# Kernel optimization log

Measured on AMD Instinct MI355X. Metric: run time of the kernel, lower is better.

The kernel has to match this reference:

```python
"""One inference step of a hybrid decoder layer stack (Hymba-style parallel head groups).

Each layer: RMSNorm -> single combined input projection whose columns are partitioned
between two parallel head groups reading the same normalised input:
  A) Griffin RG-LRU recurrent group (12 heads x 128): gelu gate branch * RG-LRU(conv4(x_a))
  B) short gated convolution group (8 channel groups x 128): B * conv3(C * v)
Each group output gets a per-head RMSNorm; the outputs are concatenated and sent through
ONE output projection, added to the residual. Then RMSNorm -> gated MLP whose gate branch
passes a causal depthwise width-3 convolution before GeLU (ConvFFN), residual add.
A final RMSNorm closes the trunk. 16 learned meta tokens are prepended to prompt sequences.

Inputs:
  x_prompt        (BATCH, SEQ, D_MODEL)
  x_sample        (DEC_BATCH, DEC_SEQ, D_MODEL)
  state_lru_h     (DEPTH, DEC_BATCH, D_A)              RG-LRU hidden state
  state_lru_conv  (DEPTH, DEC_BATCH, CONV_A-1, D_A)    last 3 pre-conv rows of RG-LRU branch
  state_sconv     (DEPTH, DEC_BATCH, CONV_B-1, D_B)    last 2 rows of C*v (short-conv input)
  state_ffn_conv  (DEPTH, DEC_BATCH, CONV_F-1, D_FF)   last 2 up-projected gate rows of ConvFFN
  meta_tokens     (N_META, D_MODEL)
  per-layer weights stacked on a leading DEPTH axis, g_final (D_MODEL,)

Output tuple:
  y_prompt            (BATCH, SEQ, D_MODEL)
  y_sample            (DEC_BATCH, DEC_SEQ, D_MODEL)
  new_p_lru_h         (DEPTH, BATCH, D_A)
  new_p_lru_conv      (DEPTH, BATCH, CONV_A-1, D_A)
  new_p_sconv         (DEPTH, BATCH, CONV_B-1, D_B)
  new_p_ffn_conv      (DEPTH, BATCH, CONV_F-1, D_FF)
  new_s_lru_h         (DEPTH, DEC_BATCH, D_A)
  new_s_lru_conv      (DEPTH, DEC_BATCH, CONV_A-1, D_A)
  new_s_sconv         (DEPTH, DEC_BATCH, CONV_B-1, D_B)
  new_s_ffn_conv      (DEPTH, DEC_BATCH, CONV_F-1, D_FF)
"""
import jax, jax.numpy as jnp
from jax import lax

D_MODEL = 2048
BATCH = 4
SEQ = 2048
DEPTH = 1
DEC_BATCH = 128
DEC_SEQ = 8

N_META = 16
D_A = 1536
LRU_BLOCK = 128
N_LRU_BLOCKS = D_A // LRU_BLOCK
CONV_A = 4
LRU_C = 8.0
D_B = 1024
N_SC_GROUPS = 8
CONV_B = 3
D_MIX = D_A + D_B
D_IN = 2 * D_A + 3 * D_B
D_FF = 3 * D_MODEL
CONV_F = 3
EPS = 1e-6


def rmsnorm(x, g):
    xf = x.astype(jnp.float32)
    ms = jnp.mean(xf * xf, axis=-1, keepdims=True)
    return (xf * lax.rsqrt(ms + EPS) * g.astype(jnp.float32)).astype(x.dtype)


def group_rmsnorm(y, g, n_groups):
    shp = y.shape
    yf = y.astype(jnp.float32).reshape(shp[:-1] + (n_groups, shp[-1] // n_groups))
    ms = jnp.mean(yf * yf, axis=-1, keepdims=True)
    yn = (yf * lax.rsqrt(ms + EPS)).reshape(shp)
    return (yn * g.astype(jnp.float32)).astype(y.dtype)


def causal_dwconv(x, buf, w):
    width = w.shape[0]
    t_len = x.shape[1]
    xp = jnp.concatenate([buf.astype(x.dtype), x], axis=1)
    w = w.astype(x.dtype)
    y = xp[:, 0:t_len] * w[0]
    for k in range(1, width):
        y = y + xp[:, k:k + t_len] * w[k]
    return y, xp[:, t_len:]


def rg_lru(x, h0, w_gate_a, b_gate_a, w_gate_x, b_gate_x, lam):
    bsz, t_len, _ = x.shape
    xf = x.astype(jnp.float32)
    xb = xf.reshape(bsz, t_len, N_LRU_BLOCKS, LRU_BLOCK)
    r = jax.nn.sigmoid(jnp.einsum("btnk,nkj->btnj", xb, w_gate_a.astype(jnp.float32)).reshape(bsz, t_len, D_A)
                       + b_gate_a.astype(jnp.float32))
    i = jax.nn.sigmoid(jnp.einsum("btnk,nkj->btnj", xb, w_gate_x.astype(jnp.float32)).reshape(bsz, t_len, D_A)
                       + b_gate_x.astype(jnp.float32))
    log_a = -LRU_C * r * jax.nn.softplus(-lam.astype(jnp.float32))
    a = jnp.exp(log_a)
    u = jnp.sqrt(-jnp.expm1(2.0 * log_a)) * (i * xf)

    def step(h, au):
        a_t, u_t = au
        h = a_t * h + u_t
        return h, h

    h_last, hs = lax.scan(step, h0.astype(jnp.float32),
                          (jnp.swapaxes(a, 0, 1), jnp.swapaxes(u, 0, 1)))
    return jnp.swapaxes(hs, 0, 1), h_last


def hybrid_layer(x, st_h, st_rconv, st_sconv, st_fconv,
                 g_mix, w_in, conv_a_w, conv_a_b, w_gate_a, b_gate_a, w_gate_x, b_gate_x,
                 lru_lambda, conv_b_w, g_out_a, g_out_b, w_o, g_ffn, w_up, conv_f_w,
                 conv_f_b, w_down):
    xn = rmsnorm(x, g_mix)
    z = jnp.einsum("btd,de->bte", xn, w_in)
    xa, ga, gb, gc, vb = jnp.split(z, [D_A, 2 * D_A, 2 * D_A + D_B, 2 * D_A + 2 * D_B], axis=-1)
    xa_c, new_rconv = causal_dwconv(xa, st_rconv, conv_a_w)
    xa_c = xa_c + conv_a_b
    hs, new_h = rg_lru(xa_c, st_h, w_gate_a, b_gate_a, w_gate_x, b_gate_x, lru_lambda)
    y_a = jax.nn.gelu(ga) * hs.astype(x.dtype)
    u = gc * vb
    uc, new_sconv = causal_dwconv(u, st_sconv, conv_b_w)
    y_b = gb * uc
    y_mix = jnp.concatenate([group_rmsnorm(y_a, g_out_a, N_LRU_BLOCKS),
                             group_rmsnorm(y_b, g_out_b, N_SC_GROUPS)], axis=-1)
    x = x + jnp.einsum("bte,ed->btd", y_mix, w_o)
    xn2 = rmsnorm(x, g_ffn)
    up = jnp.einsum("btd,df->btf", xn2, w_up)
    gate, val = jnp.split(up, [D_FF], axis=-1)
    gate_c, new_fconv = causal_dwconv(gate, st_fconv, conv_f_w)
    hid = jax.nn.gelu(gate_c + conv_f_b) * val
    x = x + jnp.einsum("btf,fd->btd", hid, w_down)
    return x, new_h, new_rconv, new_sconv, new_fconv


def setup_inputs(seed: int = 0) -> dict:
    key = jax.random.key(seed)
    ks = jax.random.split(key, 32)
    f32 = jnp.float32
    L = DEPTH

    def nrm(k, shape, scale):
        return jax.random.normal(k, shape, f32) * scale

    a0 = jax.random.uniform(ks[15], (L, D_A), f32, 0.9, 0.999)
    return {
        "x_prompt": nrm(ks[0], (BATCH, SEQ, D_MODEL), 1.0),
        "x_sample": nrm(ks[1], (DEC_BATCH, DEC_SEQ, D_MODEL), 1.0),
        "state_lru_h": nrm(ks[2], (L, DEC_BATCH, D_A), 0.5),
        "state_lru_conv": nrm(ks[3], (L, DEC_BATCH, CONV_A - 1, D_A), 1.0),
        "state_sconv": nrm(ks[4], (L, DEC_BATCH, CONV_B - 1, D_B), 1.0),
        "state_ffn_conv": nrm(ks[5], (L, DEC_BATCH, CONV_F - 1, D_FF), 1.0),
        "meta_tokens": nrm(ks[6], (N_META, D_MODEL), 1.0),
        "g_mix": 1.0 + nrm(ks[7], (L, D_MODEL), 0.02),
        "w_in": nrm(ks[8], (L, D_MODEL, D_IN), D_MODEL ** -0.5),
        "conv_a_w": nrm(ks[9], (L, CONV_A, D_A), CONV_A ** -0.5),
        "conv_a_b": nrm(ks[10], (L, D_A), 0.02),
        "w_gate_a": nrm(ks[11], (L, N_LRU_BLOCKS, LRU_BLOCK, LRU_BLOCK), LRU_BLOCK ** -0.5),
        "b_gate_a": nrm(ks[12], (L, D_A), 0.02),
        "w_gate_x": nrm(ks[13], (L, N_LRU_BLOCKS, LRU_BLOCK, LRU_BLOCK), LRU_BLOCK ** -0.5),
        "b_gate_x": nrm(ks[14], (L, D_A), 0.02),
        "lru_lambda": jnp.log(a0) - jnp.log1p(-a0),
        "conv_b_w": nrm(ks[16], (L, CONV_B, D_B), CONV_B ** -0.5),
        "g_out_a": 1.0 + nrm(ks[17], (L, D_A), 0.02),
        "g_out_b": 1.0 + nrm(ks[18], (L, D_B), 0.02),
        "w_o": nrm(ks[19], (L, D_MIX, D_MODEL), D_MIX ** -0.5),
        "g_ffn": 1.0 + nrm(ks[20], (L, D_MODEL), 0.02),
        "w_up": nrm(ks[21], (L, D_MODEL, 2 * D_FF), D_MODEL ** -0.5),
        "conv_f_w": nrm(ks[22], (L, CONV_F, D_FF), CONV_F ** -0.5),
        "conv_f_b": nrm(ks[23], (L, D_FF), 0.02),
        "w_down": nrm(ks[24], (L, D_FF, D_MODEL), D_FF ** -0.5),
        "g_final": 1.0 + nrm(ks[25], (D_MODEL,), 0.02),
    }


def reference(x_prompt, x_sample, state_lru_h, state_lru_conv, state_sconv, state_ffn_conv,
              meta_tokens, g_mix, w_in, conv_a_w, conv_a_b, w_gate_a, b_gate_a, w_gate_x,
              b_gate_x, lru_lambda, conv_b_w, g_out_a, g_out_b, w_o, g_ffn, w_up, conv_f_w,
              conv_f_b, w_down, g_final):
    dt = x_prompt.dtype
    meta = jnp.broadcast_to(meta_tokens.astype(dt)[None], (BATCH, N_META, D_MODEL))
    xp = jnp.concatenate([meta, x_prompt], axis=1)
    xs = x_sample
    zero_h = jnp.zeros((BATCH, D_A), jnp.float32)
    zero_rconv = jnp.zeros((BATCH, CONV_A - 1, D_A), dt)
    zero_sconv = jnp.zeros((BATCH, CONV_B - 1, D_B), dt)
    zero_fconv = jnp.zeros((BATCH, CONV_F - 1, D_FF), dt)

    p_h, p_rc, p_sc, p_fc = [], [], [], []
    s_h, s_rc, s_sc, s_fc = [], [], [], []
    for l in range(DEPTH):
        lw = (g_mix[l], w_in[l], conv_a_w[l], conv_a_b[l], w_gate_a[l], b_gate_a[l],
              w_gate_x[l], b_gate_x[l], lru_lambda[l], conv_b_w[l], g_out_a[l], g_out_b[l],
              w_o[l], g_ffn[l], w_up[l], conv_f_w[l], conv_f_b[l], w_down[l])
        xp, h1, rc1, sc1, fc1 = hybrid_layer(xp, zero_h, zero_rconv, zero_sconv, zero_fconv, *lw)
        xs, h2, rc2, sc2, fc2 = hybrid_layer(xs, state_lru_h[l], state_lru_conv[l],
                                             state_sconv[l], state_ffn_conv[l], *lw)
        p_h.append(h1); p_rc.append(rc1); p_sc.append(sc1); p_fc.append(fc1)
        s_h.append(h2); s_rc.append(rc2); s_sc.append(sc2); s_fc.append(fc2)

    y_prompt = rmsnorm(xp, g_final)[:, N_META:]
    y_sample = rmsnorm(xs, g_final)
    return (y_prompt, y_sample,
            jnp.stack(p_h), jnp.stack(p_rc), jnp.stack(p_sc), jnp.stack(p_fc),
            jnp.stack(s_h), jnp.stack(s_rc), jnp.stack(s_sc), jnp.stack(s_fc))
```

## Files before the change

### kernel.hip

```cpp
#include <hip/hip_runtime.h>
#include <cstdio>

#ifndef REP_MASK
#define REP_MASK 0x00
#endif
#ifndef MK_N_LAUNCHES
#define MK_N_LAUNCHES 1
#endif

#define LAS __attribute__((address_space(3)))
#define CAS __attribute__((address_space(4)))
typedef unsigned short bf16_t;
typedef short bf16x8 __attribute__((ext_vector_type(8)));
typedef float f32x4 __attribute__((ext_vector_type(4)));
typedef unsigned u32x4 __attribute__((ext_vector_type(4)));
typedef unsigned u32x2 __attribute__((ext_vector_type(2)));

constexpr int D = 2048, NMETA = 16, SEQ = 2048, TP = SEQ + NMETA, NB = 4, MPR = NB * TP;
constexpr int NS = 128, TS = 8, MSR = NS * TS, M = MPR + MSR;
constexpr int MP = 9472;
constexpr int DA = 1536, DB = 1024, DIN = 6144, DMIX = 2560, DFF = 6144, NH = 12;
constexpr float EPS = 1e-6f;
constexpr int NCH = 33;
constexpr size_t O_YP = 0, O_YS = O_YP + (size_t)NB * SEQ * D, O_PH = O_YS + (size_t)MSR * D, O_PRC = O_PH + NB * DA,
// ... 10 lines not shown
constexpr size_t WS_WG = WS_WDN + (size_t)D * DFF * 2;
constexpr size_t WS_XB = WS_WG + (size_t)2 * NH * 128 * 128 * 2;
constexpr size_t XB_ROWS = 9600;
constexpr size_t WS_Z = WS_XB + XB_ROWS * D * 2;
constexpr size_t WS_YM = WS_Z + (size_t)MP * DIN * 2;
constexpr size_t WS_RS1 = WS_YM + (size_t)MP * DMIX * 2;
constexpr size_t WS_SSQ = WS_RS1 + (size_t)MP * 4;
constexpr size_t WS_TOT = WS_SSQ + (size_t)MP * 32 * 4;
constexpr size_t WS_END = WS_TOT + (size_t)NB * NCH * DA * 2 * 4;

struct Params;
typedef const CAS Params& PRef;
struct Params {
    const float *x_prompt, *x_sample, *st_h, *st_rc, *st_sc, *st_fc, *meta, *g_mix, *w_in, *conv_a_w, *conv_a_b, *w_gate_a, *b_gate_a,
        *w_gate_x, *b_gate_x, *lam, *conv_b_w, *g_out_a, *g_out_b, *w_o, *g_ffn, *w_up, *conv_f_w, *conv_f_b, *w_down, *g_final;
    float* out; unsigned char* ws; int ph_lo, ph_hi;
};

__device__ __forceinline__ unsigned cvt_pk_bf16(float lo, float hi) { unsigned r; asm volatile("v_cvt_pk_bf16_f32 %0, %1, %2" : "=v"(r) : "v"(lo), "v"(hi)); return r; }
__device__ __forceinline__ float bf_lo(unsigned w) { return __builtin_bit_cast(float, w << 16); }
__device__ __forceinline__ float bf_hi(unsigned w) { return __builtin_bit_cast(float, w & 0xffff0000u); }
__device__ __forceinline__ void unpack8(const u32x4 w, float (&f)[8]) { f[0] = bf_lo(w.x); f[1] = bf_hi(w.x); f[2] = bf_lo(w.y); f[3] = bf_hi(w.y); f[4] = bf_lo(w.z); f[5] = bf_hi(w.z); f[6] = bf_lo(w.w); f[7] = bf_hi(w.w); }
__device__ __forceinline__ u32x4 pack8(const float (&f)[8]) { u32x4 w; w.x = cvt_pk_bf16(f[0], f[1]); w.y = cvt_pk_bf16(f[2], f[3]); w.z = cvt_pk_bf16(f[4], f[5]); w.w = cvt_pk_bf16(f[6], f[7]); return w; }
__device__ __forceinline__ float wave_sum(float v) {
#pragma unroll
    for (int o = 1; o < 64; o <<= 1) v += __shfl_xor(v, o);
    return v;
}
__device__ __forceinline__ float sum16(float v) {
    v += __shfl_xor(v, 1); v += __shfl_xor(v, 2); v += __shfl_xor(v, 4); v += __shfl_xor(v, 8); return v;
}
__device__ __forceinline__ float sigmoidf_(float x) { return __builtin_amdgcn_rcpf(1.0f + __expf(-x)); }
__device__ __forceinline__ float gelu_tanh(float x) {
    const float t = x * (1.0f + 0.044715f * x * x) * (-2.0f * 0.7978845608028654f * 1.4426950408889634f);
    return x * __builtin_amdgcn_rcpf(1.0f + __builtin_amdgcn_exp2f(t));
}
__device__ __forceinline__ int opaque_tid() { int t = threadIdx.x; asm volatile("" : "+v"(t)); return t; }
template <int CTRL> __device__ __forceinline__ float dppf(float old, float src) {
    return __builtin_bit_cast(float, __builtin_amdgcn_update_dpp(__builtin_bit_cast(int, old), __builtin_bit_cast(int, src), CTRL, 0xF, 0xF, false));
}
__device__ __forceinline__ void row_decode(int r, int& is_s, int& seq, int& t) {
    if (r < MPR) { seq = (r >= TP) + (r >= 2 * TP) + (r >= 3 * TP); t = r - seq * TP; is_s = 0; }
    else { const int q = r - MPR; seq = q >> 3; t = q & 7; is_s = 1; }
}
__device__ __forceinline__ const float* x_row_ptr(const float* xp, const float* xs, const float* meta, int r) {
    int is_s, seq, t; row_decode(r, is_s, seq, t);
    if (is_s) return xs + (size_t)(r - MPR) * D;
    return t < NMETA ? meta + (size_t)t * D : xp + ((size_t)seq * SEQ + (t - NMETA)) * D;
}
__device__ __forceinline__ float* y_row_ptr(float* out, int r) {
    if (r >= M) return nullptr;
    int is_s, seq, t; row_decode(r, is_s, seq, t);
    if (is_s) return out + O_YS + (size_t)(r - MPR) * D;
    return t < NMETA ? nullptr : out + O_YP + ((size_t)seq * SEQ + (t - NMETA)) * D;
}

namespace pg8 {
constexpr int BM = 256, BK = 64, HALF = 128, HTB = HALF * BK * 2, STAGE_BYTES = 8 * HTB, NXCD = 8, WGM = 2;
__host__ __device__ __forceinline__ int lds_byte(int r, int c) { const int st = (r >> 4) * 2 + (c >> 5), rr = r & 15, cc = c & 31, ob = rr * 64 + cc * 2; return st * 1024 + (ob ^ (((ob >> 9) & 1) << 5)); }
__host__ __device__ __forceinline__ void stage_rc(int b, int& R, int& C) { const int st = b / 1024, sb = b % 1024, swz = sb ^ (((sb >> 9) & 1) << 5); R = (st >> 1) * 16 + swz / 64; C = (st & 1) * 32 + (swz % 64) / 2; }
struct Unit { int pm, pn, kb, nk, piece, lu, idx; };
struct Gemm { const bf16_t* A; const bf16_t* Bt; int nM, nN, K; size_t a_tstep, a_hstep; };
struct StaticOrder {
    int nM, nN, nwg, G, c, nt, split, nfull, nleft, limit = 1 << 20, first = 0;
    __device__ __forceinline__ void init(int nM_, int nN_, int G_, int c_, int nt_, int split_) { nM = nM_; nN = nN_; nwg = nM * nN; G = G_; c = c_; nt = nt_; nfull = (nwg / G) * G; nleft = nwg - nfull;
        split = (split_ > 1 && nleft > 0 && nleft * split_ <= G && (nt / split_) * split_ == nt && ((nt / split_) & 1) == 0) ? split_ : 1; }
    __device__ __forceinline__ void map(int L, Unit& u) const {
        int wgid = L; { const int q = nwg / NXCD, r = nwg % NXCD, xcd = wgid % NXCD, off = wgid / NXCD; wgid = (xcd < r ? xcd * (q + 1) : r * (q + 1) + (xcd - r) * q) + off; }
        const int nig = WGM * nN, gid = wgid / nig, rem = wgid - gid * nig, fm = gid * WGM, glast = nM % WGM;
        if (nM - fm >= WGM || glast == 0) { u.pm = fm + (rem & (WGM - 1)); u.pn = rem / WGM; }
        else { u.pm = fm + rem % glast; u.pn = rem / glast; }
    }
    __device__ __forceinline__ bool next(int i, Unit& u) const {
        u.kb = 0; u.nk = nt; u.piece = -1; u.lu = 0; u.idx = i;
        i += first; if (i >= limit) return false;
        const long L = (long)i * G + c;
        if (L < nfull || split == 1) { if (L >= nwg) return false; map((int)L, u); return true; }
        if (L >= nfull + G || c >= nleft * split) return false;
        u.lu = c % nleft; u.piece = c / nleft; u.nk = nt / split; u.kb = u.piece * u.nk; map(nfull + u.lu, u); return true;
    }
};

template <int P, int A, int Mi>
__device__ __forceinline__ void reduce_rowgroup(f32x4 (&acc)[2][2][4][2], const float* slab0, int tid) {
    const float* sp = slab0 + (size_t)((A * 4 + Mi) * 4) * 8192 + tid * 4;
#pragma unroll
    for (int b = 0; b < 2; ++b)
#pragma unroll
        for (int n = 0; n < 2; ++n) {
            f32x4 sum = (f32x4){0.f, 0.f, 0.f, 0.f};
#pragma unroll
            for (int src = 0; src < 4; ++src) { if (src == P) sum += acc[A][b][Mi][n]; else sum += *(const f32x4*)(sp + (size_t)src * 8192 + (b * 2 + n) * 2048); }
            acc[A][b][Mi][n] = sum;
        }
}
template <class Epi, bool FFNMAP, bool ALIGN_EPI, bool SP2>
__device__ __forceinline__ void gemm_phase(LAS unsigned char* lds, const Gemm g, const StaticOrder& S, const Epi& E, float* slabs, unsigned* tickets, bool dry = false) {
    int tid = threadIdx.x; asm volatile("" : "+v"(tid));
    const int wid = __builtin_amdgcn_readfirstlane(tid >> 6), lane = tid & 63, wr = wid >> 2, wc = wid & 3, fr = lane & 15, fq = lane >> 4;
    const int K = g.K;
    unsigned voffA[2], voffB[2];
#pragma unroll
    for (int i = 0; i < 2; ++i) { int R, C; stage_rc(tid * 16 + i * 8192, R, C); const int Ra = FFNMAP ? (126 * (R >> 6) + 4 * (R & 15) + ((R >> 4) & 3)) : R;
        voffA[i] = (unsigned)(Ra * K + C) * 2u; voffB[i] = (unsigned)(R * K + C) * 2u; }
    const size_t kstep = (size_t)(BK * 2);
    const size_t hstepA = g.a_hstep, tstepA = g.a_tstep;
    const size_t hstepB = (size_t)HALF * K * 2, tstepB = 2 * hstepB;
    const unsigned ldsw = (unsigned)wid * 1024u;
    const int aoff = lds_byte(wr * 64 + fr, fq * 8), boff = lds_byte(wc * 32 + fr, fq * 8);
#define PG8_SA(b, h) (((b) * 2 + (h)) * HTB)
#define PG8_SB(b, h) ((4 + (b) * 2 + (h)) * HTB)
#define PG8_STAGE(bufoff, gbase, voff) do { _Pragma("unroll") for (int _i = 0; _i < 2; ++_i) \
        __builtin_amdgcn_global_load_lds((const unsigned*)((const char*)(gbase) + (voff)[_i]), (LAS unsigned*)(lds + (bufoff) + ldsw + _i * 8192), 16, 0, 0); } while (0)
#define PG8_LDA(dst, b, h) do { _Pragma("unroll") for (int m = 0; m < 4; ++m) _Pragma("unroll") for (int k = 0; k < 2; ++k) dst[m][k] = *(const LAS bf16x8*)(lds + PG8_SA(b, h) + aoff + m * 2048 + k * 1024); } while (0)
#define PG8_LDB(dst, b, h) do { _Pragma("unroll") for (int n = 0; n < 2; ++n) _Pragma("unroll") for (int k = 0; k < 2; ++k) dst[n][k] = *(const LAS bf16x8*)(lds + PG8_SB(b, h) + boff + n * 2048 + k * 1024); } while (0)
#define PG8_MMA(ai, bj, At, Bt) do { __builtin_amdgcn_s_setprio(1); _Pragma("unroll") for (int m = 0; m < 4; ++m) _Pragma("unroll") for (int n = 0; n < 2; ++n) _Pragma("unroll") for (int k = 0; k < 2; ++k) \
        acc[ai][bj][m][n] = __builtin_amdgcn_mfma_f32_16x16x32_bf16(Bt[n][k], At[m][k], acc[ai][bj][m][n], 0, 0, 0); __builtin_amdgcn_s_setprio(0); } while (0)
#define PG8_WAIT_V(n) asm volatile("s_waitcnt vmcnt(" #n ")" ::: "memory")
#define PG8_WAIT_L(n) asm volatile("s_waitcnt lgkmcnt(" #n ")" ::: "memory")
#define PG8_BAR __builtin_amdgcn_s_barrier()
#define PG8_SCHED __builtin_amdgcn_sched_barrier(0)
    Unit cur, nxt; int ui = 0;
    if (!S.next(0, cur)) return;
    f32x4 acc[2][2][4][2];
#pragma unroll
    for (int a = 0; a < 2; ++a)
#pragma unroll
// ... 43 lines not shown
            PG8_LDA(At, 0, 1); PG8_STAGE(PG8_SA(0, 0), a2, voffA);
            PG8_BAR; PG8_WAIT_L(0); PG8_MMA(1, 0, At, B0); PG8_BAR; PG8_SCHED;
            PG8_STAGE(PG8_SB(0, 1), b2 + hstepB, voffB);
            PG8_WAIT_V(6); PG8_BAR; PG8_MMA(1, 1, At, B1); PG8_BAR;
            PG8_LDB(B0, 1, 0); PG8_SCHED; PG8_LDA(At, 1, 0); PG8_STAGE(PG8_SA(0, 1), a2 + hstepA, voffA);
            PG8_WAIT_L(8); PG8_BAR; PG8_WAIT_L(0); PG8_MMA(0, 0, At, B0); PG8_BAR; PG8_SCHED;
            PG8_LDB(B1, 1, 1); PG8_STAGE(PG8_SB(1, 0), b3, voffB);
            PG8_BAR; PG8_WAIT_L(0); PG8_MMA(0, 1, At, B1); PG8_BAR;
            PG8_LDA(At, 1, 1); PG8_STAGE(PG8_SA(1, 0), a3, voffA);
            PG8_BAR; PG8_WAIT_L(0); PG8_MMA(1, 0, At, B0); PG8_BAR; PG8_SCHED;
            PG8_STAGE(PG8_SB(1, 1), b3 + hstepB, voffB);
            PG8_WAIT_V(6); PG8_BAR; PG8_MMA(1, 1, At, B1); PG8_BAR;
            }
        }
        if constexpr (ALIGN_EPI) { if (wr == 0) PG8_BAR; }
        if (cur.piece < 0 && !dry) E(acc, cur, wr, wc, fr, fq);
        if (!has_next) break;
#pragma unroll
        for (int a = 0; a < 2; ++a)
#pragma unroll
            for (int b = 0; b < 2; ++b)
#pragma unroll
                for (int m = 0; m < 4; ++m)
#pragma unroll
                    for (int n = 0; n < 2; ++n) acc[a][b][m][n] = (f32x4){0.f, 0.f, 0.f, 0.f};
        cur = nxt; cA = nA; cB = nB; ++ui;
        if constexpr (ALIGN_EPI) { if (wr == 1) PG8_BAR; }
    }
    PG8_WAIT_V(0);
    if constexpr (!ALIGN_EPI) { if (wr == 0) PG8_BAR; }
    PG8_BAR;
    if constexpr (Epi::SPLIT) {
    if (cur.piece >= 0 && !dry) {
        float* slab0 = slabs + (size_t)cur.lu * (8 * 4 * 8192);
        {
            const __amdgpu_buffer_rsrc_t rs = __builtin_amdgcn_make_buffer_rsrc((void*)slab0, (short)0, 8 * 4 * 32768, 0x00020000);
#pragma unroll
            for (int a = 0; a < 2; ++a)
#pragma unroll
                for (int m = 0; m < 4; ++m) {
                    const int gq = a * 4 + m;
                    if ((gq >> 1) != cur.piece) {
#pragma unroll
                        for (int b = 0; b < 2; ++b)
#pragma unroll
                            for (int n = 0; n < 2; ++n) __builtin_amdgcn_raw_buffer_store_b128(__builtin_bit_cast(u32x4, acc[a][b][m][n]), rs, (gq * 4 + cur.piece) * 32768 + (b * 2 + n) * 8192 + tid * 16, 0, 16);
                    }
                }
        }
        asm volatile("s_waitcnt vmcnt(0)" ::: "memory");
        __syncthreads();
        if (tid == 0) {
            __hip_atomic_fetch_add(tickets + 64 * cur.lu, 1u, __ATOMIC_RELAXED, __HIP_MEMORY_SCOPE_AGENT);
            unsigned sp = 0;
            while (__hip_atomic_load(tickets + 64 * cur.lu, __ATOMIC_RELAXED, __HIP_MEMORY_SCOPE_AGENT) < 4u) { __builtin_amdgcn_s_sleep(2); if (++sp > (1u << 20)) break; }
            __builtin_amdgcn_fence(__ATOMIC_ACQUIRE, "agent"); asm volatile("s_waitcnt vmcnt(0)" ::: "memory");
        }
        __syncthreads();
        switch (cur.piece) {
            case 0: reduce_rowgroup<0, 0, 0>(acc, slab0, tid); reduce_rowgroup<0, 0, 1>(acc, slab0, tid); break;
            case 1: reduce_rowgroup<1, 0, 2>(acc, slab0, tid); reduce_rowgroup<1, 0, 3>(acc, slab0, tid); break;
            case 2: reduce_rowgroup<2, 1, 0>(acc, slab0, tid); reduce_rowgroup<2, 1, 1>(acc, slab0, tid); break;
            default: reduce_rowgroup<3, 1, 2>(acc, slab0, tid); reduce_rowgroup<3, 1, 3>(acc, slab0, tid); break;
        }
        E(acc, cur, wr, wc, fr, fq, 3u << (2 * cur.piece));
    }
    }
#undef PG8_SA
#undef PG8_SB
#undef PG8_STAGE
#undef PG8_LDA
#undef PG8_LDB
#undef PG8_MMA
#undef PG8_WAIT_V
#undef PG8_WAIT_L
#undef PG8_BAR
#undef PG8_SCHED
}
}
// ... 111 lines not shown
    __device__ __forceinline__ void body(Acc& acc, const pg8::Unit& u, int wr, int wc, int fr, int fq, int gbase, int f0,
                                         const f32x4 (&wv)[4][2]) const {
#pragma unroll
        for (int ai = 0; ai < 2; ++ai) {
            f32x4 s3[2], s2[2];
#pragma unroll
            for (int n = 0; n < 2; ++n)
#pragma unroll
                for (int e = 0; e < 4; ++e) {
                    const float o3 = ai == 0 ? 0.f : dppf<0x121>(0.f, acc[0][0][3][n][e]), o2 = ai == 0 ? 0.f : dppf<0x121>(0.f, acc[0][0][2][n][e]);
                    s3[n][e] = dppf<0x111>(o3, acc[ai][0][3][n][e]); s2[n][e] = dppf<0x111>(o2, acc[ai][0][2][n][e]);
                }
#pragma unroll
            for (int m = 0; m < 4; ++m) {
                const int j = 64 * ai + 4 * fr + m, r = gbase + j;
                const f32x4 c0 = acc[ai][0][m][0], c1 = acc[ai][0][m][1];
                f32x4 p1a = m == 0 ? s3[0] : acc[ai][0][m == 0 ? 0 : m - 1][0], p1b = m == 0 ? s3[1] : acc[ai][0][m == 0 ? 0 : m - 1][1];
                f32x4 p2a = m == 0 ? s2[0] : (m == 1 ? s3[0] : acc[ai][0][m < 2 ? 0 : m - 2][0]), p2b = m == 0 ? s2[1] : (m == 1 ? s3[1] : acc[ai][0][m < 2 ? 0 : m - 2][1]);
                bool valid = j >= 2;
                int is_s = 0, seq = 0, t = 2;
                if constexpr (!PLAIN) {
                    valid = valid && (r < M);
                    row_decode(valid ? r : 0, is_s, seq, t);
                    if (valid && t < 2) {
                        f32x4 s0a = (f32x4){0.f, 0.f, 0.f, 0.f}, s0b = s0a, s1a = s0a, s1b = s0a;
                        if (is_s) { const float* sp = st_fc + (size_t)seq * 2 * DFF + f0; s0a = *(const f32x4*)sp; s0b = *(const f32x4*)(sp + 4); s1a = *(const f32x4*)(sp + DFF); s1b = *(const f32x4*)(sp + DFF + 4); }
                        if (t == 0) { p1a = s1a; p1b = s1b; p2a = s0a; p2b = s0b; } else { p2a = s1a; p2b = s1b; }
                    }
                }
                const f32x4 ga = wv[0][0] * p2a + wv[1][0] * p1a + wv[2][0] * c0 + wv[3][0], gb = wv[0][1] * p2b + wv[1][1] * p1b + wv[2][1] * c1 + wv[3][1];
                const f32x4 va = acc[ai][1][m][0], vb = acc[ai][1][m][1];
                if (valid) {
                    u32x4 w;
                    w.x = cvt_pk_bf16(gelu_tanh(ga[0]) * va[0], gelu_tanh(ga[1]) * va[1]); w.y = cvt_pk_bf16(gelu_tanh(ga[2]) * va[2], gelu_tanh(ga[3]) * va[3]);
                    w.z = cvt_pk_bf16(gelu_tanh(gb[0]) * vb[0], gelu_tanh(gb[1]) * vb[1]); w.w = cvt_pk_bf16(gelu_tanh(gb[2]) * vb[2], gelu_tanh(gb[3]) * vb[3]);
                    *(u32x4*)(hid + (size_t)r * DFF + f0) = w;
                    if constexpr (!PLAIN) {
                        const int T = is_s ? TS : TP;
                        if (t >= T - 2) { float* so = out + (is_s ? O_SFC : O_PFC) + ((size_t)seq * 2 + (t - (T - 2))) * DFF + f0; *(f32x4*)so = c0; *(f32x4*)(so + 4) = c1; }
                    }
                }
            }
            __builtin_amdgcn_sched_barrier(0);
        }
    }
    __device__ __forceinline__ void operator()(Acc& acc, const pg8::Unit& u, int wr, int wc, int fr, int fq) const {
        asm volatile("" : "+v"(fr), "+v"(fq));
        const int gbase = 252 * u.pm - 2 + 126 * wr;
        const int f0 = 128 * u.pn + 32 * wc + 8 * fq;
        const LAS float* wt = wtab + u.idx * 512 + 32 * wc + 8 * fq;
        f32x4 wv[4][2];
#pragma unroll
        for (int k = 0; k < 4; ++k) { wv[k][0] = *(const LAS f32x4*)(wt + 128 * k); wv[k][1] = *(const LAS f32x4*)(wt + 128 * k + 4); }
        const LAS float* rt = rstab + u.idx * 256 + wr * 128 + 4 * fr;
#pragma unroll
        for (int ai = 0; ai < 2; ++ai) {
            const f32x4 rs4 = *(const LAS f32x4*)(rt + 64 * ai);
#pragma unroll
            for (int m = 0; m < 4; ++m)
#pragma unroll
                for (int bj = 0; bj < 2; ++bj)
#pragma unroll
                    for (int n = 0; n < 2; ++n) acc[ai][bj][m][n] *= rs4[m];
        }
        const int lo = gbase, hi = gbase + 127;
        bool plain = hi < MPR && lo >= 0;
#pragma unroll
        for (int b2 = 0; b2 < NB; ++b2) { const int s0 = b2 * TP; if (lo <= s0 + 1 && hi >= s0) plain = false; if (lo <= s0 + TP - 1 && hi >= s0 + TP - 2) plain = false; }
// ... 228 lines not shown
        const int t8 = fr & 7, sq = (r - MPR) >> 3;
        u32x4 x4[4], g4[4];
#pragma unroll
        for (int ks = 0; ks < 4; ++ks) { x4[ks] = xnext[ks]; if constexpr (PASS == 2) g4[ks] = *(const u32x4*)(z + (size_t)r * DIN + DA + gch + 32 * ks); }
        { const int rn_ = (blk + 1 < nblk) ? r + 16 : r;
#pragma unroll
          for (int ks = 0; ks < 4; ++ks) xnext[ks] = *(const u32x4*)(z + (size_t)rn_ * DIN + gch + 32 * ks); }
        float xc[4][8];
        bf16x8 bfrag[4];
#pragma unroll
        for (int ks = 0; ks < 4; ++ks) {
            float xf[8]; unpack8(x4[ks], xf);
            const f32x4 w0a = *(const LAS f32x4*)(CT + 0 * 128 + 32 * ks), w0b = *(const LAS f32x4*)(CT + 0 * 128 + 32 * ks + 4);
            const f32x4 w1a = *(const LAS f32x4*)(CT + 1 * 128 + 32 * ks), w1b = *(const LAS f32x4*)(CT + 1 * 128 + 32 * ks + 4);
            const f32x4 w2a = *(const LAS f32x4*)(CT + 2 * 128 + 32 * ks), w2b = *(const LAS f32x4*)(CT + 2 * 128 + 32 * ks + 4);
            const f32x4 w3a = *(const LAS f32x4*)(CT + 3 * 128 + 32 * ks), w3b = *(const LAS f32x4*)(CT + 3 * 128 + 32 * ks + 4);
            const f32x4 cba = *(const LAS f32x4*)(CT + 4 * 128 + 32 * ks), cbb = *(const LAS f32x4*)(CT + 4 * 128 + 32 * ks + 4);
            if constexpr (IS_S) {
                const float* sp = p.st_rc + (size_t)sq * 3 * DA + gch + 32 * ks;
                const f32x4 b0a = *(const f32x4*)sp, b0b = *(const f32x4*)(sp + 4), b1a = *(const f32x4*)(sp + DA), b1b = *(const f32x4*)(sp + DA + 4), b2a = *(const f32x4*)(sp + 2 * DA), b2b = *(const f32x4*)(sp + 2 * DA + 4);
#pragma unroll
                for (int e = 0; e < 8; ++e) {
                    const float bb0 = e < 4 ? b0a[e & 3] : b0b[e & 3], bb1 = e < 4 ? b1a[e & 3] : b1b[e & 3], bb2 = e < 4 ? b2a[e & 3] : b2b[e & 3];
                    const float s1 = dppf<0x111>(0.f, xf[e]), s2 = dppf<0x112>(0.f, xf[e]), s3 = dppf<0x113>(0.f, xf[e]);
                    const float x1 = t8 >= 1 ? s1 : bb2;
                    const float x2 = t8 >= 2 ? s2 : (t8 == 1 ? bb2 : bb1);
                    const float x3 = t8 >= 3 ? s3 : (t8 == 2 ? bb2 : (t8 == 1 ? bb1 : bb0));
                    const float w0 = e < 4 ? w0a[e & 3] : w0b[e & 3], w1 = e < 4 ? w1a[e & 3] : w1b[e & 3], w2 = e < 4 ? w2a[e & 3] : w2b[e & 3], w3 = e < 4 ? w3a[e & 3] : w3b[e & 3];
                    xc[ks][e] = (e < 4 ? cba[e & 3] : cbb[e & 3]) + w3 * xf[e] + w2 * x1 + w1 * x2 + w0 * x3;
                }
            } else {
                float pf[8]; unpack8(prevx[ks], pf);
#pragma unroll
                for (int e = 0; e < 8; ++e) {
                    const float x1 = dppf<0x111>(dppf<0x121>(0.f, pf[e]), xf[e]);
                    const float x2 = dppf<0x112>(dppf<0x122>(0.f, pf[e]), xf[e]);
                    const float x3 = dppf<0x113>(dppf<0x123>(0.f, pf[e]), xf[e]);
                    const float w0 = e < 4 ? w0a[e & 3] : w0b[e & 3], w1 = e < 4 ? w1a[e & 3] : w1b[e & 3], w2 = e < 4 ? w2a[e & 3] : w2b[e & 3], w3 = e < 4 ? w3a[e & 3] : w3b[e & 3];
                    xc[ks][e] = (e < 4 ? cba[e & 3] : cbb[e & 3]) + w3 * xf[e] + w2 * x1 + w1 * x2 + w0 * x3;
                }
                prevx[ks] = x4[ks];
            }
            bfrag[ks] = __builtin_bit_cast(bf16x8, pack8(xc[ks]));
        }
        f32x4 aa[8], ax[8];
#pragma unroll
        for (int nb = 0; nb < 8; ++nb) { aa[nb] = (f32x4){0.f, 0.f, 0.f, 0.f}; ax[nb] = (f32x4){0.f, 0.f, 0.f, 0.f}; }
#pragma unroll
        for (int ks = 0; ks < 4; ++ks)
#pragma unroll
            for (int nb = 0; nb < 8; ++nb) {
                const bf16x8 wa = *(const LAS bf16x8*)(lds + L_WA + (16 * nb + fr) * LW_STRIDE + (32 * ks + 8 * fq) * 2);
                const bf16x8 wx = *(const LAS bf16x8*)(lds + L_WX + (16 * nb + fr) * LW_STRIDE + (32 * ks + 8 * fq) * 2);
                aa[nb] = __builtin_amdgcn_mfma_f32_16x16x32_bf16(wa, bfrag[ks], aa[nb], 0, 0, 0);
                ax[nb] = __builtin_amdgcn_mfma_f32_16x16x32_bf16(wx, bfrag[ks], ax[nb], 0, 0, 0);
            }
        float y[4][8]; float ss = 0.f;
#pragma unroll
        for (int ks = 0; ks < 4; ++ks) {
            const f32x4 bga0 = *(const LAS f32x4*)(CT + 5 * 128 + 32 * ks), bga1 = *(const LAS f32x4*)(CT + 5 * 128 + 32 * ks + 4);
            const f32x4 bgx0 = *(const LAS f32x4*)(CT + 6 * 128 + 32 * ks), bgx1 = *(const LAS f32x4*)(CT + 6 * 128 + 32 * ks + 4);
            const f32x4 sp0 = *(const LAS f32x4*)(CT + 7 * 128 + 32 * ks), sp1 = *(const LAS f32x4*)(CT + 7 * 128 + 32 * ks + 4);
            float gav[8];
            if constexpr (PASS == 2) unpack8(g4[ks], gav);
            f32x4 h0a, h0b;
            if constexpr (IS_S) { const float* hp = p.st_h + (size_t)sq * DA + gch + 32 * ks; h0a = *(const f32x4*)hp; h0b = *(const f32x4*)(hp + 4); }
            float hv[8], Pv[8], Sv[8];
#pragma unroll
            for (int e = 0; e < 8; ++e) {
                const int nb = 2 * ks + (e >> 2), rg = e & 3;
                const float rr = __builtin_amdgcn_rcpf(1.0f + __builtin_amdgcn_exp2f(__builtin_fmaf(aa[nb][rg], -1.4426950408889634f, e < 4 ? bga0[rg] : bga1[rg])));
                const float ii = __builtin_amdgcn_rcpf(1.0f + __builtin_amdgcn_exp2f(__builtin_fmaf(ax[nb][rg], -1.4426950408889634f, e < 4 ? bgx0[rg] : bgx1[rg])));
                const float a = __builtin_amdgcn_exp2f(rr * (e < 4 ? sp0[rg] : sp1[rg]));
                const float om = __builtin_fmaf(-a, a, 1.0f);
                Pv[e] = a; Sv[e] = __builtin_amdgcn_sqrtf(om > 0.f ? om : 0.f) * (ii * xc[ks][e]);
            }
            if constexpr (IS_S) {
#pragma unroll
                for (int e = 0; e < 8; ++e) { scan8(Pv[e], Sv[e], t8); hv[e] = __builtin_fmaf(Pv[e], e < 4 ? h0a[e & 3] : h0b[e & 3], Sv[e]); }
            } else {
#pragma unroll
                for (int e = 0; e < 8; e += 2) scan16x2(Pv[e], Sv[e], Pv[e + 1], Sv[e + 1]);
#pragma unroll
                for (int e = 0; e < 8; ++e) {
                    hv[e] = __builtin_fmaf(Pv[e], hin[ks][e], Sv[e]);
                    hin[ks][e] = bcast15(hv[e], lane);
                    if constexpr (PASS == 1) Pt[ks][e] *= bcast15(Pv[e], lane);
                }
            }
            if constexpr (PASS == 2) {
#pragma unroll
                for (int e = 0; e < 8; ++e) { y[ks][e] = gelu_tanh(gav[e]) * hv[e]; ss += y[ks][e] * y[ks][e]; }
            }
            if constexpr (PASS == 2) {
                if (IS_S ? (t8 == 7) : (seg == LRU_NSEG - 1 && fr == 15)) {
                    float* ho = p.out + (IS_S ? O_SH + (size_t)sq * DA : O_PH + (size_t)b * DA) + gch + 32 * ks;
                    *(f32x4*)ho = (f32x4){hv[0], hv[1], hv[2], hv[3]}; *(f32x4*)(ho + 4) = (f32x4){hv[4], hv[5], hv[6], hv[7]};
                }
            }
        }
        if constexpr (PASS == 2) {
            ss += __shfl_xor(ss, 16); ss += __shfl_xor(ss, 32);
            const float rn = __builtin_amdgcn_rsqf(ss * (1.0f / 128.0f) + EPS);
#pragma unroll
            for (int ks = 0; ks < 4; ++ks) {
                const f32x4 g0 = *(const LAS f32x4*)(CT + 8 * 128 + 32 * ks), g1 = *(const LAS f32x4*)(CT + 8 * 128 + 32 * ks + 4);
                float o[8];
#pragma unroll
                for (int e = 0; e < 8; ++e) o[e] = y[ks][e] * rn * (e < 4 ? g0[e & 3] : g1[e & 3]);
                *(u32x4*)(ym + (size_t)r * DMIX + gch + 32 * ks) = pack8(o);
            }
        }
    }
    if constexpr (PASS == 1 && !IS_S) {
        if (fr == 0) {
            float* tp = tot + ((size_t)(b * LRU_NSEG + seg) * 2) * DA + gch;
#pragma unroll
            for (int ks = 0; ks < 4; ++ks) {
                *(f32x4*)(tp + 32 * ks) = (f32x4){Pt[ks][0], Pt[ks][1], Pt[ks][2], Pt[ks][3]}; *(f32x4*)(tp + 32 * ks + 4) = (f32x4){Pt[ks][4], Pt[ks][5], Pt[ks][6], Pt[ks][7]};
                *(f32x4*)(tp + DA + 32 * ks) = (f32x4){hin[ks][0], hin[ks][1], hin[ks][2], hin[ks][3]}; *(f32x4*)(tp + DA + 32 * ks + 4) = (f32x4){hin[ks][4], hin[ks][5], hin[ks][6], hin[ks][7]};
            }
        }
    }
}
template <int PASS>
// ... 95 lines not shown
            else XB_SPIN(xb_ld(&bar[XB_TOPGEN]) == tg, bar);
            __builtin_amdgcn_fence(__ATOMIC_ACQUIRE, "agent");
            xb_add(&bar[XB_XGEN(b.x)], 1u);
            asm volatile("s_waitcnt vmcnt(0)" ::: "memory");
        } else {
            XB_SPIN(xb_ld(&bar[XB_XGEN(b.x)]) == gen, bar);
            __builtin_amdgcn_fence(__ATOMIC_ACQUIRE, "agent");
            asm volatile("s_waitcnt vmcnt(0)" ::: "memory");
        }
    }
    __syncthreads();
}

constexpr int LDS_BYTES = 131072 + 1024 + 8 * 1024 + 8 * 2048;
constexpr int N_PHASES = 8;
__global__ void __launch_bounds__(512, 2) hymba_fwd(Params p) {
    extern __shared__ __attribute__((aligned(16))) unsigned char lds_raw[];
    LAS unsigned char* lds = (LAS unsigned char*)lds_raw;
    constexpr int G = GRID;
    if ((int)gridDim.x != GRID) return;
    const CAS Params* kp = (const CAS Params*)__builtin_amdgcn_kernarg_segment_ptr();
#define P_HERE (*({ const CAS Params* q_ = kp; asm volatile("" : "+s"(q_)); q_; }))
    unsigned char* ws = p.ws;
    volatile LAS unsigned* misc = (volatile LAS unsigned*)(lds + 131072);
    if (threadIdx.x < 8) misc[threadIdx.x] = 0u;
    __syncthreads();
    XcdBarrier bar = xcd_barrier_post((unsigned*)ws, misc);
    const int lo = p.ph_lo, hi = p.ph_hi;
#ifndef PH_MASK
#define PH_MASK 0xff
#endif
#define IN(k) (((PH_MASK >> (k)) & 1) && lo <= (k) && (k) < hi)
#define SEAM(k) do { if (IN(k) && IN((k) + 1)) xcd_barrier(bar); } while (0)
#define REPEAT(k) for (int rep_ = 0; rep_ < ((((REP_MASK) >> (k)) & 1) ? 2 : 1); ++rep_, (rep_ < ((((REP_MASK) >> (k)) & 1) ? 2 : 1) ? xcd_barrier(bar) : (void)0))
    if ((REP_MASK >> 12) & 1) { xcd_barrier(bar); xcd_barrier(bar); xcd_barrier(bar); xcd_barrier(bar); }
    if (IN(0)) REPEAT(0) phase0(P_HERE, lds, G);
    SEAM(0);
    if (IN(1)) REPEAT(1) {
        pg8::Gemm g{(const bf16_t*)(ws + WS_XB) + (size_t)16 * D, (const bf16_t*)(ws + WS_WIN), MP / 256, DIN / 256, D, (size_t)256 * D * 2, (size_t)128 * D * 2};
        pg8::StaticOrder S; S.init(g.nM, g.nN, G, (int)blockIdx.x, D / 64, 1);
        LAS float* rstab1 = (LAS float*)(lds + 131072 + 1024);
        rstd1_table((const float*)(ws + WS_RS1), rstab1, S); __syncthreads();
        PRef q = P_HERE; EpiZ E{rstab1, (bf16_t*)(ws + WS_Z), q.out};
        pg8::gemm_phase<EpiZ, false, true, true>(lds, g, S, E, nullptr, nullptr);
        if ((int)blockIdx.x >= P1_TAIL_WG0 && G == 256) convert_items(P_HERE, lds, ((int)blockIdx.x - P1_TAIL_WG0) * 8 + (opaque_tid() >> 6), (G - P1_TAIL_WG0) * 8, IT_O, IT_S1);
        else if (G != 256) convert_items(P_HERE, lds, (int)blockIdx.x * 8 + (opaque_tid() >> 6), G * 8, IT_O, IT_S3);
    }
    SEAM(1);
    if (IN(2)) REPEAT(2) mixer_phase<1>(P_HERE, lds, G);
    SEAM(2);
    if (IN(3)) REPEAT(3) mixer_phase<2>(P_HERE, lds, G);
    SEAM(3);
    if (IN(4)) REPEAT(4) {
        pg8::Gemm g{(const bf16_t*)(ws + WS_YM), (const bf16_t*)(ws + WS_WO), MP / 256, D / 256, DMIX, (size_t)256 * DMIX * 2, (size_t)128 * DMIX * 2};
        pg8::StaticOrder S; S.init(g.nM, g.nN, G, (int)blockIdx.x, DMIX / 64, P4_SPLIT);
        EpiX1 E{(bf16_t*)(ws + WS_XB) + (size_t)16 * D, (float*)(ws + WS_SSQ)};
        pg8::gemm_phase<EpiX1, false, true, true>(lds, g, S, E, (float*)(ws + WS_Z), (unsigned*)ws + CW_TK4 + rep_ * 128 * 64);
        if ((int)blockIdx.x >= P4_TAIL_WG0 && G == 256) convert_items(P_HERE, lds, ((int)blockIdx.x - P4_TAIL_WG0) * 8 + (opaque_tid() >> 6), (G - P4_TAIL_WG0) * 8, IT_S3, IT_G);
        else if (G != 256) convert_items(P_HERE, lds, (int)blockIdx.x * 8 + (opaque_tid() >> 6), G * 8, IT_S3, IT_G);
    }
    SEAM(4);
    if (IN(5)) REPEAT(5) {
        pg8::Gemm g{(const bf16_t*)(ws + WS_XB) + (size_t)14 * D, (const bf16_t*)(ws + WS_WUP), 37, 2 * DFF / 256, D, (size_t)252 * D * 2, (size_t)64 * D * 2};
        pg8::StaticOrder S; S.init(g.nM, g.nN, G, (int)blockIdx.x, D / 64, 1);
        LAS float* rstab = (LAS float*)(lds + 131072 + 1024); LAS float* wtab = rstab + 8 * 256;
        PRef q = P_HERE; ffn_rstd_table((const float*)(ws + WS_SSQ), q.conv_f_w, q.conv_f_b, rstab, wtab, S); __syncthreads();
        EpiFFN E{q.st_fc, (bf16_t*)(ws + WS_Z), q.out, rstab, wtab};
// ... 40 lines not shown
```

Before: 1.047 ms.

## Store split-K partial slabs in bf16 and pack elementwise math into float2

Split-K partial accumulators are now converted to bf16 before being written to the workspace slabs, and unpacked during the reduction. This halves the slab write and read traffic but adds rounding error to the partial sums. Separately, the GeLU-mul, the RG-LRU gate and decay math, and the conv4 tap sums are rewritten on two-wide float vectors so the compiler can emit packed FP32 instructions. The GeLU polynomial is also refactored into a single FMA, and the REPEAT loop is marked nounroll.

```diff
diff --git a/kernel.hip b/kernel.hip
--- a/kernel.hip
+++ b/kernel.hip
@@ -66,10 +66,20 @@
 }
 __device__ __forceinline__ float sigmoidf_(float x) { return __builtin_amdgcn_rcpf(1.0f + __expf(-x)); }
 __device__ __forceinline__ float gelu_tanh(float x) {
-    const float t = x * (1.0f + 0.044715f * x * x) * (-2.0f * 0.7978845608028654f * 1.4426950408889634f);
+    constexpr float K1 = -2.0f * 0.7978845608028654f * 1.4426950408889634f, K2 = K1 * 0.044715f;
+    const float t = x * __builtin_fmaf(x * x, K2, K1);
     return x * __builtin_amdgcn_rcpf(1.0f + __builtin_amdgcn_exp2f(t));
 }
 __device__ __forceinline__ int opaque_tid() { int t = threadIdx.x; asm volatile("" : "+v"(t)); return t; }
+typedef float f32x2 __attribute__((ext_vector_type(2)));
+__device__ __forceinline__ f32x2 gelu_mul2(f32x2 g, f32x2 v) {
+    constexpr float K1 = -2.0f * 0.7978845608028654f * 1.4426950408889634f, K2 = K1 * 0.044715f;
+    const f32x2 t = g * ((g * g) * K2 + K1);
+    f32x2 e; e.x = __builtin_amdgcn_exp2f(t.x); e.y = __builtin_amdgcn_exp2f(t.y);
+    const f32x2 d = e + 1.0f;
+    f32x2 r; r.x = __builtin_amdgcn_rcpf(d.x); r.y = __builtin_amdgcn_rcpf(d.y);
+    return (g * v) * r;
+}
 template <int CTRL> __device__ __forceinline__ float dppf(float old, float src) {
     return __builtin_bit_cast(float, __builtin_amdgcn_update_dpp(__builtin_bit_cast(int, old), __builtin_bit_cast(int, src), CTRL, 0xF, 0xF, false));
 }
@@ -116,17 +126,18 @@
 };
 
 template <int P, int A, int Mi>
-__device__ __forceinline__ void reduce_rowgroup(f32x4 (&acc)[2][2][4][2], const float* slab0, int tid) {
-    const float* sp = slab0 + (size_t)((A * 4 + Mi) * 4) * 8192 + tid * 4;
-#pragma unroll
-    for (int b = 0; b < 2; ++b)
-#pragma unroll
-        for (int n = 0; n < 2; ++n) {
-            f32x4 sum = (f32x4){0.f, 0.f, 0.f, 0.f};
-#pragma unroll
-            for (int src = 0; src < 4; ++src) { if (src == P) sum += acc[A][b][Mi][n]; else sum += *(const f32x4*)(sp + (size_t)src * 8192 + (b * 2 + n) * 2048); }
-            acc[A][b][Mi][n] = sum;
-        }
+__device__ __forceinline__ void reduce_rowgroup(f32x4 (&acc)[2][2][4][2], const unsigned char* slab0, int tid) {
+    const unsigned char* sp = slab0 + (size_t)((A * 4 + Mi) * 4) * 16384 + tid * 16;
+#pragma unroll
+    for (int b = 0; b < 2; ++b) {
+        f32x4 s0 = (f32x4){0.f, 0.f, 0.f, 0.f}, s1 = s0;
+#pragma unroll
+        for (int src = 0; src < 4; ++src) {
+            if (src == P) { s0 += acc[A][b][Mi][0]; s1 += acc[A][b][Mi][1]; }
+            else { float f[8]; unpack8(*(const u32x4*)(sp + (size_t)src * 16384 + b * 8192), f); s0 += (f32x4){f[0], f[1], f[2], f[3]}; s1 += (f32x4){f[4], f[5], f[6], f[7]}; }
+        }
+        acc[A][b][Mi][0] = s0; acc[A][b][Mi][1] = s1;
+    }
 }
 template <class Epi, bool FFNMAP, bool ALIGN_EPI, bool SP2>
 __device__ __forceinline__ void gemm_phase(LAS unsigned char* lds, const Gemm g, const StaticOrder& S, const Epi& E, float* slabs, unsigned* tickets, bool dry = false) {
@@ -236,9 +247,9 @@
     PG8_BAR;
     if constexpr (Epi::SPLIT) {
     if (cur.piece >= 0 && !dry) {
-        float* slab0 = slabs + (size_t)cur.lu * (8 * 4 * 8192);
+        unsigned char* slab0 = (unsigned char*)slabs + (size_t)cur.lu * (8 * 4 * 16384);
         {
-            const __amdgpu_buffer_rsrc_t rs = __builtin_amdgcn_make_buffer_rsrc((void*)slab0, (short)0, 8 * 4 * 32768, 0x00020000);
+            const __amdgpu_buffer_rsrc_t rs = __builtin_amdgcn_make_buffer_rsrc((void*)slab0, (short)0, 8 * 4 * 16384, 0x00020000);
 #pragma unroll
             for (int a = 0; a < 2; ++a)
 #pragma unroll
@@ -246,9 +257,9 @@
                     const int gq = a * 4 + m;
                     if ((gq >> 1) != cur.piece) {
 #pragma unroll
-                        for (int b = 0; b < 2; ++b)
-#pragma unroll
-                            for (int n = 0; n < 2; ++n) __builtin_amdgcn_raw_buffer_store_b128(__builtin_bit_cast(u32x4, acc[a][b][m][n]), rs, (gq * 4 + cur.piece) * 32768 + (b * 2 + n) * 8192 + tid * 16, 0, 16);
+                        for (int b = 0; b < 2; ++b) { const f32x4 v0 = acc[a][b][m][0], v1 = acc[a][b][m][1];
+                            u32x4 w; w.x = cvt_pk_bf16(v0[0], v0[1]); w.y = cvt_pk_bf16(v0[2], v0[3]); w.z = cvt_pk_bf16(v1[0], v1[1]); w.w = cvt_pk_bf16(v1[2], v1[3]);
+                            __builtin_amdgcn_raw_buffer_store_b128(w, rs, (gq * 4 + cur.piece) * 16384 + b * 8192 + tid * 16, 0, 16); }
                     }
                 }
         }
@@ -426,8 +437,9 @@
                 const f32x4 va = acc[ai][1][m][0], vb = acc[ai][1][m][1];
                 if (valid) {
                     u32x4 w;
-                    w.x = cvt_pk_bf16(gelu_tanh(ga[0]) * va[0], gelu_tanh(ga[1]) * va[1]); w.y = cvt_pk_bf16(gelu_tanh(ga[2]) * va[2], gelu_tanh(ga[3]) * va[3]);
-                    w.z = cvt_pk_bf16(gelu_tanh(gb[0]) * vb[0], gelu_tanh(gb[1]) * vb[1]); w.w = cvt_pk_bf16(gelu_tanh(gb[2]) * vb[2], gelu_tanh(gb[3]) * vb[3]);
+                    const f32x2 h0 = gelu_mul2((f32x2){ga[0], ga[1]}, (f32x2){va[0], va[1]}), h1 = gelu_mul2((f32x2){ga[2], ga[3]}, (f32x2){va[2], va[3]});
+                    const f32x2 h2 = gelu_mul2((f32x2){gb[0], gb[1]}, (f32x2){vb[0], vb[1]}), h3 = gelu_mul2((f32x2){gb[2], gb[3]}, (f32x2){vb[2], vb[3]});
+                    w.x = cvt_pk_bf16(h0.x, h0.y); w.y = cvt_pk_bf16(h1.x, h1.y); w.z = cvt_pk_bf16(h2.x, h2.y); w.w = cvt_pk_bf16(h3.x, h3.y);
                     *(u32x4*)(hid + (size_t)r * DFF + f0) = w;
                     if constexpr (!PLAIN) {
                         const int T = is_s ? TS : TP;
@@ -722,12 +734,21 @@
             } else {
                 float pf[8]; unpack8(prevx[ks], pf);
 #pragma unroll
-                for (int e = 0; e < 8; ++e) {
-                    const float x1 = dppf<0x111>(dppf<0x121>(0.f, pf[e]), xf[e]);
-                    const float x2 = dppf<0x112>(dppf<0x122>(0.f, pf[e]), xf[e]);
-                    const float x3 = dppf<0x113>(dppf<0x123>(0.f, pf[e]), xf[e]);
-                    const float w0 = e < 4 ? w0a[e & 3] : w0b[e & 3], w1 = e < 4 ? w1a[e & 3] : w1b[e & 3], w2 = e < 4 ? w2a[e & 3] : w2b[e & 3], w3 = e < 4 ? w3a[e & 3] : w3b[e & 3];
-                    xc[ks][e] = (e < 4 ? cba[e & 3] : cbb[e & 3]) + w3 * xf[e] + w2 * x1 + w1 * x2 + w0 * x3;
+                for (int e = 0; e < 8; e += 2) {
+                    f32x2 x0, x1, x2, x3;
+#pragma unroll
+                    for (int q = 0; q < 2; ++q) {
+                        x0[q] = xf[e + q];
+                        x1[q] = dppf<0x111>(dppf<0x121>(0.f, pf[e + q]), xf[e + q]);
+                        x2[q] = dppf<0x112>(dppf<0x122>(0.f, pf[e + q]), xf[e + q]);
+                        x3[q] = dppf<0x113>(dppf<0x123>(0.f, pf[e + q]), xf[e + q]);
+                    }
+                    const int c = e & 3;
+                    const f32x2 w0 = e < 4 ? (f32x2){w0a[c], w0a[c + 1]} : (f32x2){w0b[c], w0b[c + 1]}, w1 = e < 4 ? (f32x2){w1a[c], w1a[c + 1]} : (f32x2){w1b[c], w1b[c + 1]};
+                    const f32x2 w2 = e < 4 ? (f32x2){w2a[c], w2a[c + 1]} : (f32x2){w2b[c], w2b[c + 1]}, w3 = e < 4 ? (f32x2){w3a[c], w3a[c + 1]} : (f32x2){w3b[c], w3b[c + 1]};
+                    const f32x2 cbv = e < 4 ? (f32x2){cba[c], cba[c + 1]} : (f32x2){cbb[c], cbb[c + 1]};
+                    const f32x2 r = cbv + w3 * x0 + w2 * x1 + w1 * x2 + w0 * x3;
+                    xc[ks][e] = r.x; xc[ks][e + 1] = r.y;
                 }
                 prevx[ks] = x4[ks];
             }
@@ -757,13 +778,20 @@
             if constexpr (IS_S) { const float* hp = p.st_h + (size_t)sq * DA + gch + 32 * ks; h0a = *(const f32x4*)hp; h0b = *(const f32x4*)(hp + 4); }
             float hv[8], Pv[8], Sv[8];
 #pragma unroll
-            for (int e = 0; e < 8; ++e) {
+            for (int e = 0; e < 8; e += 2) {
                 const int nb = 2 * ks + (e >> 2), rg = e & 3;
-                const float rr = __builtin_amdgcn_rcpf(1.0f + __builtin_amdgcn_exp2f(__builtin_fmaf(aa[nb][rg], -1.4426950408889634f, e < 4 ? bga0[rg] : bga1[rg])));
-                const float ii = __builtin_amdgcn_rcpf(1.0f + __builtin_amdgcn_exp2f(__builtin_fmaf(ax[nb][rg], -1.4426950408889634f, e < 4 ? bgx0[rg] : bgx1[rg])));
-                const float a = __builtin_amdgcn_exp2f(rr * (e < 4 ? sp0[rg] : sp1[rg]));
-                const float om = __builtin_fmaf(-a, a, 1.0f);
-                Pv[e] = a; Sv[e] = __builtin_amdgcn_sqrtf(om > 0.f ? om : 0.f) * (ii * xc[ks][e]);
+                const f32x2 ba = e < 4 ? (f32x2){bga0[rg], bga0[rg + 1]} : (f32x2){bga1[rg], bga1[rg + 1]}, bx = e < 4 ? (f32x2){bgx0[rg], bgx0[rg + 1]} : (f32x2){bgx1[rg], bgx1[rg + 1]};
+                const f32x2 spv = e < 4 ? (f32x2){sp0[rg], sp0[rg + 1]} : (f32x2){sp1[rg], sp1[rg + 1]};
+                const f32x2 ta = (f32x2){aa[nb][rg], aa[nb][rg + 1]} * -1.4426950408889634f + ba, tx = (f32x2){ax[nb][rg], ax[nb][rg + 1]} * -1.4426950408889634f + bx;
+                f32x2 ea, ex; ea.x = __builtin_amdgcn_exp2f(ta.x); ea.y = __builtin_amdgcn_exp2f(ta.y); ex.x = __builtin_amdgcn_exp2f(tx.x); ex.y = __builtin_amdgcn_exp2f(tx.y);
+                ea = ea + 1.0f; ex = ex + 1.0f;
+                f32x2 rr, ii; rr.x = __builtin_amdgcn_rcpf(ea.x); rr.y = __builtin_amdgcn_rcpf(ea.y); ii.x = __builtin_amdgcn_rcpf(ex.x); ii.y = __builtin_amdgcn_rcpf(ex.y);
+                const f32x2 la = rr * spv;
+                f32x2 a; a.x = __builtin_amdgcn_exp2f(la.x); a.y = __builtin_amdgcn_exp2f(la.y);
+                const f32x2 om = 1.0f - a * a;
+                f32x2 sq; sq.x = __builtin_amdgcn_sqrtf(om.x > 0.f ? om.x : 0.f); sq.y = __builtin_amdgcn_sqrtf(om.y > 0.f ? om.y : 0.f);
+                const f32x2 uu = sq * (ii * (f32x2){xc[ks][e], xc[ks][e + 1]});
+                Pv[e] = a.x; Pv[e + 1] = a.y; Sv[e] = uu.x; Sv[e + 1] = uu.y;
             }
             if constexpr (IS_S) {
 #pragma unroll
@@ -780,7 +808,7 @@
             }
             if constexpr (PASS == 2) {
 #pragma unroll
-                for (int e = 0; e < 8; ++e) { y[ks][e] = gelu_tanh(gav[e]) * hv[e]; ss += y[ks][e] * y[ks][e]; }
+                for (int e = 0; e < 8; e += 2) { const f32x2 yy = gelu_mul2((f32x2){gav[e], gav[e + 1]}, (f32x2){hv[e], hv[e + 1]}); y[ks][e] = yy.x; y[ks][e + 1] = yy.y; ss += yy.x * yy.x + yy.y * yy.y; }
             }
             if constexpr (PASS == 2) {
                 if (IS_S ? (t8 == 7) : (seg == LRU_NSEG - 1 && fr == 15)) {
@@ -942,7 +970,7 @@
 #endif
 #define IN(k) (((PH_MASK >> (k)) & 1) && lo <= (k) && (k) < hi)
 #define SEAM(k) do { if (IN(k) && IN((k) + 1)) xcd_barrier(bar); } while (0)
-#define REPEAT(k) for (int rep_ = 0; rep_ < ((((REP_MASK) >> (k)) & 1) ? 2 : 1); ++rep_, (rep_ < ((((REP_MASK) >> (k)) & 1) ? 2 : 1) ? xcd_barrier(bar) : (void)0))
+#define REPEAT(k) _Pragma("nounroll") for (int rep_ = 0; rep_ < ((((REP_MASK) >> (k)) & 1) ? 2 : 1); ++rep_, (rep_ < ((((REP_MASK) >> (k)) & 1) ? 2 : 1) ? xcd_barrier(bar) : (void)0))
     if ((REP_MASK >> 12) & 1) { xcd_barrier(bar); xcd_barrier(bar); xcd_barrier(bar); xcd_barrier(bar); }
     if (IN(0)) REPEAT(0) phase0(P_HERE, lds, G);
     SEAM(0);
```

Result: no change. 1.031 ms (-1.5%).
